# Performance work log

Measured on AMD Instinct MI355X. Metric: run time of the kernel, lower is better.

## Reference

```python
import math
import jax, jax.numpy as jnp
from jax import lax

D_MODEL = 1024
BATCH = 8
SEQ = 2048
DEPTH = 1
DEC_BATCH = 128
DEC_SEQ = 4

MIX_SSM = D_MODEL // 2
MIX_CONV = D_MODEL - MIX_SSM
SSM_GROUP_CH = 16
SSM_GROUPS = MIX_SSM // SSM_GROUP_CH
SSM_STATE = 64
CONV_K = 3
N_MEM = 256
XATTN_HEADS = 4
XATTN_HEAD_DIM = D_MODEL // XATTN_HEADS
D_FF = 256 * ((8 * D_MODEL // 3 + 255) // 256)
FFN_CONV_K = 3
EPS = 1e-6


F32 = jnp.float32


def rms_norm(x, g):
    xf = x.astype(F32)
    y = xf * lax.rsqrt(jnp.mean(xf * xf, axis=-1, keepdims=True) + EPS)
    return (y * g.astype(F32)).astype(x.dtype)


def causal_dwconv(x, w, prev):
    k = w.shape[0]
    t = x.shape[1]
    xp = jnp.concatenate([prev.astype(x.dtype), x], axis=1)
    y = xp[:, 0:t] * w[0]
    for j in range(1, k):
        y = y + xp[:, j:j + t] * w[j]
    return y, xp[:, t:]


def _complex_affine_combine(e1, e2):
    ar1, ai1, br1, bi1 = e1
    ar2, ai2, br2, bi2 = e2
    return (ar2 * ar1 - ai2 * ai1,
            ar2 * ai1 + ai2 * ar1,
            ar2 * br1 - ai2 * bi1 + br2,
            ar2 * bi1 + ai2 * br1 + bi2)


def s5_ssm(u, A_re, A_im, log_dt, B_re, B_im, C_re, C_im, D, s0):
    b, t, _ = u.shape
    G, P, N = SSM_GROUPS, SSM_GROUP_CH, SSM_STATE
    uf = u.astype(F32).reshape(b, t, G, P)
    dt = jnp.exp(log_dt.astype(F32))[:, None]
    lr = A_re.astype(F32)
    li = A_im.astype(F32)
    mag = jnp.exp(dt * lr)
    ph = dt * li
    ar = mag * jnp.cos(ph)
    ai = mag * jnp.sin(ph)
    den = lr * lr + li * li
    cr = ((ar - 1.0) * lr + ai * li) / den
    ci = (ai * lr - (ar - 1.0) * li) / den
    Br = B_re.astype(F32)
    Bi = B_im.astype(F32)
    bbr = cr[..., None] * Br - ci[..., None] * Bi
    bbi = cr[..., None] * Bi + ci[..., None] * Br
    bu_r = jnp.einsum('gnp,btgp->tbgn', bbr, uf)
    bu_i = jnp.einsum('gnp,btgp->tbgn', bbi, uf)
    a_r = jnp.broadcast_to(ar[None, None], (t, 1, G, N))
    a_i = jnp.broadcast_to(ai[None, None], (t, 1, G, N))
    acum_r, acum_i, s_r, s_i = lax.associative_scan(
        _complex_affine_combine, (a_r, a_i, bu_r, bu_i), axis=0)
    if s0 is not None:
        s0r = s0[0].astype(F32)[None]
        s0i = s0[1].astype(F32)[None]
        s_r, s_i = (s_r + acum_r * s0r - acum_i * s0i,
                    s_i + acum_r * s0i + acum_i * s0r)
    y = (jnp.einsum('gpn,tbgn->btgp', C_re.astype(F32), s_r)
         - jnp.einsum('gpn,tbgn->btgp', C_im.astype(F32), s_i)
         + D.astype(F32) * uf)
    return (y.reshape(b, t, MIX_SSM).astype(u.dtype),
            s_r[-1].astype(u.dtype), s_i[-1].astype(u.dtype))


def memory_kv(mem, g, w_k, w_v):
    b = mem.shape[0]
    m = rms_norm(mem, g)
    k = (m @ w_k).reshape(b, N_MEM, XATTN_HEADS, XATTN_HEAD_DIM)
    v = (m @ w_v).reshape(b, N_MEM, XATTN_HEADS, XATTN_HEAD_DIM)
    return k, v


def cross_attention(h, k, v, w_q, w_xo):
    b, t, _ = h.shape
    q = (h @ w_q).reshape(b, t, XATTN_HEADS, XATTN_HEAD_DIM)
    s = jnp.einsum('bthd,bmhd->bhtm', q, k.astype(q.dtype)).astype(F32) * (XATTN_HEAD_DIM ** -0.5)
    pr = jax.nn.softmax(s, axis=-1).astype(h.dtype)
    o = jnp.einsum('bhtm,bmhd->bthd', pr, v.astype(h.dtype)).reshape(b, t, XATTN_HEADS * XATTN_HEAD_DIM)
    return o @ w_xo


def decoder_layer(x, mem_k, mem_v, prev, p):
    b = x.shape[0]
    if prev is None:
        s0 = None
        conv_prev = jnp.zeros((b, CONV_K - 1, MIX_CONV), x.dtype)
        ffn_prev = jnp.zeros((b, FFN_CONV_K - 1, D_FF), x.dtype)
    else:
        s0 = (prev[0], prev[1])
        conv_prev, ffn_prev = prev[2], prev[3]

    h = rms_norm(x, p['norm_mix'])
    z = h @ p['w_in']
    u, xin, bg, cg = jnp.split(z, [MIX_SSM, MIX_SSM + MIX_CONV, MIX_SSM + 2 * MIX_CONV], axis=-1)
    y_ssm, s_re, s_im = s5_ssm(u, p['ssm_A_re'], p['ssm_A_im'], p['ssm_log_dt'], p['ssm_B_re'],
                               p['ssm_B_im'], p['ssm_C_re'], p['ssm_C_im'], p['ssm_D'], s0)
    y_ssm = jax.nn.gelu(y_ssm)
    y_ssm = y_ssm * jax.nn.sigmoid(y_ssm @ p['w_glu'] + p['b_glu'])
    conv_y, conv_buf = causal_dwconv(cg * xin, p['conv_w'], conv_prev)
    y_conv = bg * conv_y
    mixed = jnp.concatenate([rms_norm(y_ssm, p['norm_ssm_out']),
                             rms_norm(y_conv, p['norm_conv_out'])], axis=-1)
    x = x + mixed @ p['w_out']

    x = x + cross_attention(rms_norm(x, p['norm_xattn']), mem_k, mem_v, p['w_q'], p['w_xo'])

    h = rms_norm(x, p['norm_ffn'])
    a, ffn_buf = causal_dwconv(h @ p['w_up'], p['ffn_conv_w'], ffn_prev)
    x = x + (jax.nn.gelu(a) * (h @ p['w_gate'])) @ p['w_down']
    return x, (s_re, s_im, conv_buf, ffn_buf)


def setup_inputs(seed: int = 0) -> dict:
    key = jax.random.key(seed)
    ks = iter(jax.random.split(key, 48))
    L, D = DEPTH, D_MODEL
    G, N, P = SSM_GROUPS, SSM_STATE, SSM_GROUP_CH

    def nrm(shape, scale):
        return scale * jax.random.normal(next(ks), shape, F32)

    def gain(shape):
        return 1.0 + nrm(shape, 0.02)

    n_idx = jnp.arange(N, dtype=F32)
    return {
        "x_prompt": nrm((BATCH, SEQ, D), 1.0),
        "x_sample": nrm((DEC_BATCH, DEC_SEQ, D), 1.0),
        "mem_prompt": nrm((BATCH, N_MEM, D), 1.0),
        "cache_mem_k": nrm((L, DEC_BATCH, N_MEM, XATTN_HEADS, XATTN_HEAD_DIM), 1.0),
        "cache_mem_v": nrm((L, DEC_BATCH, N_MEM, XATTN_HEADS, XATTN_HEAD_DIM), 1.0),
        "state_ssm_re": nrm((L, DEC_BATCH, G, N), 0.1),
        "state_ssm_im": nrm((L, DEC_BATCH, G, N), 0.1),
        "state_conv": nrm((L, DEC_BATCH, CONV_K - 1, MIX_CONV), 1.0),
        "state_ffn_conv": nrm((L, DEC_BATCH, FFN_CONV_K - 1, D_FF), 1.0),
        "norm_mix": gain((L, D)),
        "w_in": nrm((L, D, MIX_SSM + 3 * MIX_CONV), D ** -0.5),
        "ssm_A_re": -0.5 + nrm((L, G, N), 0.01),
        "ssm_A_im": math.pi * n_idx + nrm((L, G, N), 0.01),
        "ssm_log_dt": jax.random.uniform(next(ks), (L, G), F32, math.log(1e-3), math.log(1e-1)),
        "ssm_B_re": nrm((L, G, N, P), (2 * P) ** -0.5),
        "ssm_B_im": nrm((L, G, N, P), (2 * P) ** -0.5),
        "ssm_C_re": nrm((L, G, P, N), (2 * N) ** -0.5),
        "ssm_C_im": nrm((L, G, P, N), (2 * N) ** -0.5),
        "ssm_D": nrm((L, G, P), 1.0),
        "w_glu": nrm((L, MIX_SSM, MIX_SSM), MIX_SSM ** -0.5),
        "b_glu": nrm((L, MIX_SSM), 0.02),
        "conv_w": nrm((L, CONV_K, MIX_CONV), CONV_K ** -0.5),
        "norm_ssm_out": gain((L, MIX_SSM)),
        "norm_conv_out": gain((L, MIX_CONV)),
        "w_out": nrm((L, D, D), D ** -0.5),
        "norm_xattn": gain((L, D)),
        "norm_mem": gain((L, D)),
        "w_q": nrm((L, D, XATTN_HEADS * XATTN_HEAD_DIM), D ** -0.5),
        "w_k": nrm((L, D, XATTN_HEADS * XATTN_HEAD_DIM), D ** -0.5),
        "w_v": nrm((L, D, XATTN_HEADS * XATTN_HEAD_DIM), D ** -0.5),
        "w_xo": nrm((L, XATTN_HEADS * XATTN_HEAD_DIM, D), D ** -0.5),
        "norm_ffn": gain((L, D)),
        "w_up": nrm((L, D, D_FF), D ** -0.5),
        "w_gate": nrm((L, D, D_FF), D ** -0.5),
        "ffn_conv_w": nrm((L, FFN_CONV_K, D_FF), FFN_CONV_K ** -0.5),
        "w_down": nrm((L, D_FF, D), D_FF ** -0.5),
        "norm_final": gain((D,)),
    }


def reference(x_prompt, x_sample, mem_prompt, cache_mem_k, cache_mem_v, state_ssm_re, state_ssm_im,
              state_conv, state_ffn_conv, norm_mix, w_in, ssm_A_re, ssm_A_im, ssm_log_dt, ssm_B_re,
              ssm_B_im, ssm_C_re, ssm_C_im, ssm_D, w_glu, b_glu, conv_w, norm_ssm_out, norm_conv_out,
              w_out, norm_xattn, norm_mem, w_q, w_k, w_v, w_xo, norm_ffn, w_up, w_gate, ffn_conv_w,
              w_down, norm_final):
    yp, ys = x_prompt, x_sample
    mk_p, mv_p, sre_p, sim_p, cb_p, fb_p = [], [], [], [], [], []
    sre_s, sim_s, cb_s, fb_s = [], [], [], []
    for l in range(DEPTH):
        p = dict(norm_mix=norm_mix[l], w_in=w_in[l], ssm_A_re=ssm_A_re[l], ssm_A_im=ssm_A_im[l],
                 ssm_log_dt=ssm_log_dt[l], ssm_B_re=ssm_B_re[l], ssm_B_im=ssm_B_im[l],
                 ssm_C_re=ssm_C_re[l], ssm_C_im=ssm_C_im[l], ssm_D=ssm_D[l], w_glu=w_glu[l],
                 b_glu=b_glu[l], conv_w=conv_w[l], norm_ssm_out=norm_ssm_out[l],
                 norm_conv_out=norm_conv_out[l], w_out=w_out[l], norm_xattn=norm_xattn[l],
                 w_q=w_q[l], w_xo=w_xo[l], norm_ffn=norm_ffn[l], w_up=w_up[l], w_gate=w_gate[l],
                 ffn_conv_w=ffn_conv_w[l], w_down=w_down[l])
        mk, mv = memory_kv(mem_prompt, norm_mem[l], w_k[l], w_v[l])
        yp, (a0, a1, a2, a3) = decoder_layer(yp, mk, mv, None, p)
        mk_p.append(mk); mv_p.append(mv)
        sre_p.append(a0); sim_p.append(a1); cb_p.append(a2); fb_p.append(a3)
        ys, (c0, c1, c2, c3) = decoder_layer(
            ys, cache_mem_k[l], cache_mem_v[l],
            (state_ssm_re[l], state_ssm_im[l], state_conv[l], state_ffn_conv[l]), p)
        sre_s.append(c0); sim_s.append(c1); cb_s.append(c2); fb_s.append(c3)
    yp = rms_norm(yp, norm_final)
    ys = rms_norm(ys, norm_final)
    return (yp, ys,
            jnp.stack(mk_p), jnp.stack(mv_p), jnp.stack(sre_p), jnp.stack(sim_p),
            jnp.stack(cb_p), jnp.stack(fb_p),
            jnp.stack(sre_s), jnp.stack(sim_s), jnp.stack(cb_s), jnp.stack(fb_s))
```

## Files before the change

kernel.hip:

```cpp
#include <hip/hip_runtime.h>
#include <hip/hip_cooperative_groups.h>
#include <cstdio>
#include <cstdint>
namespace cg = cooperative_groups;

#define LAS __attribute__((address_space(3)))
typedef unsigned short bf16_t;
typedef short bf16x8 __attribute__((ext_vector_type(8)));
typedef float f32x4 __attribute__((ext_vector_type(4)));
typedef float f32x2 __attribute__((ext_vector_type(2)));
typedef unsigned u32x4 __attribute__((ext_vector_type(4)));
typedef unsigned u32x2 __attribute__((ext_vector_type(2)));

constexpr int D = 1024, NP = 16384, NS = 512, MT = NP + NS;
constexpr int TP = 2048, TS = 4, BP = 8, BS = 128;
constexpr int NZ = 2048, MIX = 512, DFF = 2816, NUG = 2 * DFF;
constexpr int SG = 32, SP = 16, SN = 64, LCH = 64, NCH = TP / LCH;
constexpr int NMEM = 256, NH = 4, HD = 256;
constexpr float EPS = 1e-6f;
constexpr int NWAVES = 8, NTHREADS = 512;

constexpr size_t MiB = 1u << 20;
constexpr size_t WS_WIN = 0;
constexpr size_t WS_WKV = WS_WIN + 4 * MiB;
// ... 379 lines not shown
                f32x4 oa, ob;
#pragma unroll
                for (int e = 0; e < 4; ++e) { oa[e] = gelu_tanh(w0a[e] * p2a[e] + w1a[e] * p1a[e] + w2a[e] * ca[e]) * ga[e]; ob[e] = gelu_tanh(w0b[e] * p2b[e] + w1b[e] * p1b[e] + w2b[e] * cb[e]) * gb[e]; }
                *(u32x4*)(ACT + (size_t)row * DFF + ch0) = pack8(oa, ob);
                if (!sample) {
                    if ((u.pm & 7) == 7 && ai == 1 && wr == 1 && m == 3 && fr >= 14) { float* o = outFP + ((size_t)(u.pm >> 3) * 2 + (fr - 14)) * DFF + ch0; *(f32x4*)o = ca; *(f32x4*)(o + 4) = cb; }
                } else if ((fr & 3) >= 2) { float* o = outFS + ((size_t)((row - NP) >> 2) * 2 + ((fr & 3) - 2)) * DFF + ch0; *(f32x4*)o = ca; *(f32x4*)(o + 4) = cb; }
            }
        }
    }
};

#ifndef ONLY
#define ONLY -1
#endif
#define PH(k) (ONLY < 0 || ONLY == (k))
#define GSYNC() xcd_barrier(xb)
struct Args { const float* in[37]; float* out; unsigned char* ws; };

__device__ __forceinline__ void transpose_item(const float* W, int K, int N, bf16_t* WT, int row_off, LAS float* scr, int item, int lane, int remap = 0) {
    const int nblk = N / 32, kb = item / nblk, nb = item % nblk, k0 = 64 * kb, n0 = 32 * nb;
    if (remap) row_off = (n0 >> 7) * 256 + (n0 & 127) + (remap == 2 ? 128 : 0) - n0;
#pragma unroll 8
    for (int i = 0; i < 32; ++i) { const int kk = 2 * i + (lane >> 5); scr[kk * 33 + (lane & 31)] = W[(size_t)(k0 + kk) * N + n0 + (lane & 31)]; }
    asm volatile("s_waitcnt lgkmcnt(0)" ::: "memory");
    const int c = lane & 7;
#pragma unroll
    for (int j = 0; j < 4; ++j) { const int n = (lane >> 3) + 8 * j; const LAS float* s = scr + (8 * c) * 33 + n;
        u32x4 o; o.x = cvt_pk_bf16(s[0 * 33], s[1 * 33]); o.y = cvt_pk_bf16(s[2 * 33], s[3 * 33]); o.z = cvt_pk_bf16(s[4 * 33], s[5 * 33]); o.w = cvt_pk_bf16(s[6 * 33], s[7 * 33]);
        *(u32x4*)(WT + (size_t)(row_off + n0 + n) * K + k0 + 8 * c) = o; }
    asm volatile("s_waitcnt lgkmcnt(0)" ::: "memory");
}

__device__ __forceinline__ void add_parts(float* xrow, const float* part, int nparts, size_t pstride, int lane) {
    f32x4* xr = (f32x4*)xrow + lane; f32x4 v[4];
#pragma unroll
    for (int j = 0; j < 4; ++j) v[j] = xr[64 * j];
    for (int k = 0; k < nparts; ++k) { const f32x4* pr = (const f32x4*)(part + (size_t)k * pstride) + lane;
#pragma unroll
        for (int j = 0; j < 4; ++j) v[j] += pr[64 * j]; }
#pragma unroll
    for (int j = 0; j < 4; ++j) xr[64 * j] = v[j];
}
__device__ __forceinline__ void rms_row_bf16(const float* xrow, const float* g, bf16_t* orow, int lane) {
    const f32x4* xr = (const f32x4*)xrow + lane; f32x4 v[4]; float s = 0.f;
#pragma unroll
    for (int j = 0; j < 4; ++j) { v[j] = xr[64 * j]; s += (v[j][0] * v[j][0] + v[j][1] * v[j][1]) + (v[j][2] * v[j][2] + v[j][3] * v[j][3]); }
    const float rstd = 1.0f / sqrtf(wave_sum(s) * (1.0f / D) + EPS);
    u32x2* o8 = (u32x2*)orow + lane;
#pragma unroll
    for (int j = 0; j < 4; ++j) { const f32x4 gg = ((const f32x4*)g)[lane + 64 * j]; u32x2 w; w.x = cvt_pk_bf16(v[j][0] * rstd * gg[0], v[j][1] * rstd * gg[1]); w.y = cvt_pk_bf16(v[j][2] * rstd * gg[2], v[j][3] * rstd * gg[3]); o8[64 * j] = w; }
}
__device__ __forceinline__ void rms_row_f32(const float* xrow, const float* g, float* orow, int lane) {
    const f32x4* xr = (const f32x4*)xrow + lane; f32x4 v[4]; float s = 0.f;
#pragma unroll
    for (int j = 0; j < 4; ++j) { v[j] = xr[64 * j]; s += (v[j][0] * v[j][0] + v[j][1] * v[j][1]) + (v[j][2] * v[j][2] + v[j][3] * v[j][3]); }
    const float rstd = 1.0f / sqrtf(wave_sum(s) * (1.0f / D) + EPS);
#pragma unroll
    for (int j = 0; j < 4; ++j) { const f32x4 gg = ((const f32x4*)g)[lane + 64 * j]; ((f32x4*)orow)[lane + 64 * j] = v[j] * rstd * gg; }
}

__device__ __forceinline__ float treduce16(float (&v)[16], int lane) {
    { const bool hi = lane & 32;
#pragma unroll
      for (int i = 0; i < 8; ++i) { const float send = hi ? v[i] : v[i + 8], keep = hi ? v[i + 8] : v[i]; v[i] = keep + __shfl_xor(send, 32); } }
    { const bool hi = lane & 16;
// ... 203 lines not shown
    asm volatile("" : "+s"(t));
    return (const float*)t[k];
}
__global__ void __launch_bounds__(NTHREADS, 2) hymba_fwd(Args args) {
    extern __shared__ __attribute__((aligned(16))) unsigned char lds_raw[];
    LAS unsigned char* lds = (LAS unsigned char*)lds_raw;
    cg::grid_group grid = cg::this_grid();
    const int tid = threadIdx.x, lane = tid & 63, wave = __builtin_amdgcn_readfirstlane(tid >> 6);
    const int G = gridDim.x, bx = blockIdx.x;
    const int gw = bx * NWAVES + wave, NGW = G * NWAVES;
#define IN(k) ld_in(k)
    unsigned char* ws = (unsigned char*)ld_in(38); float* out = (float*)ld_in(37);
    unsigned* barw = (unsigned*)(ws + WS_CTL);
    volatile LAS unsigned* bst = (volatile LAS unsigned*)(lds + XCH_OFF + 8192);
    if (bx == 0) for (int i = tid; i < XCD_BAR_WORDS; i += NTHREADS) barw[i] = 0u;
    if (tid < 2) bst[tid] = 0u;
    bf16_t* WIN = (bf16_t*)(ws + WS_WIN); bf16_t* WKV = (bf16_t*)(ws + WS_WKV); bf16_t* WGLU = (bf16_t*)(ws + WS_WGLU); bf16_t* WOUT = (bf16_t*)(ws + WS_WOUT);
    bf16_t* WQ = (bf16_t*)(ws + WS_WQ); bf16_t* WXO = (bf16_t*)(ws + WS_WXO); bf16_t* WUG = (bf16_t*)(ws + WS_WUG); bf16_t* WDN = (bf16_t*)(ws + WS_WDN);
    bf16_t* H = (bf16_t*)(ws + WS_H); float* X = (float*)(ws + WS_X);
    bf16_t* Z = (bf16_t*)(ws + WS_Z); bf16_t* YG = (bf16_t*)(ws + WS_YG); float* YS = (float*)(ws + WS_YS); bf16_t* MIXN = (bf16_t*)(ws + WS_MIXN);
    bf16_t* Q = (bf16_t*)(ws + WS_Q); bf16_t* PR = (bf16_t*)(ws + WS_PR); bf16_t* O = (bf16_t*)(ws + WS_O);
    bf16_t* MN = (bf16_t*)(ws + WS_MN); bf16_t* KB = (bf16_t*)(ws + WS_KB); bf16_t* VT = (bf16_t*)(ws + WS_VT);
    float* SE = (float*)(ws + WS_SE); float* SI = (float*)(ws + WS_SI); float* BB = (float*)(ws + WS_BB); float* AT = (float*)(ws + WS_AT);
    float* PART = (float*)(ws + WS_PART); float* SSQ = (float*)(ws + WS_SSQ);
    bf16_t* BTR = (bf16_t*)(ws + WS_BTR); bf16_t* BTI = (bf16_t*)(ws + WS_BTI); bf16_t* CT = (bf16_t*)(ws + WS_CT);
    bf16_t* UG = (bf16_t*)(ws + WS_UG); bf16_t* ACT = (bf16_t*)(ws + WS_ACT);

    if (PH(0)) {
        const float* x_prompt = IN(0); const float* x_sample = IN(1); const float* mem_prompt = IN(2); const float* norm_mix = IN(9); const float* w_in = IN(10);
        const float* C_re = IN(16); const float* C_im = IN(17);
        const float* A_re = IN(11); const float* A_im = IN(12); const float* log_dt = IN(13); const float* B_re = IN(14); const float* B_im = IN(15);
        const float* w_glu = IN(19); const float* w_out = IN(24); const float* norm_mem = IN(26); const float* w_q = IN(27); const float* w_k = IN(28); const float* w_v = IN(29); const float* w_xo = IN(30);
        const float* w_up = IN(32); const float* w_gate = IN(33); const float* w_down = IN(35);
        LAS float* scr = (LAS float*)(lds + wave * 16384);
        constexpr int I_IN = 16 * 64, I_D = 16 * 32, I_GLU = 8 * 16, I_UP = 16 * 88, I_DN = 44 * 32;
        constexpr int NITEMS = I_IN + 5 * I_D + I_GLU + 2 * I_UP + I_DN;
        for (int it = gw; it < NITEMS; it += NGW) {
            int r = it;
            if (r < I_IN) { transpose_item(w_in, D, NZ, WIN, 0, scr, r, lane); continue; } r -= I_IN;
            if (r < I_D) { transpose_item(w_k, D, D, WKV, 0, scr, r, lane); continue; } r -= I_D;
            if (r < I_D) { transpose_item(w_v, D, D, WKV, D, scr, r, lane); continue; } r -= I_D;
            if (r < I_D) { transpose_item(w_out, D, D, WOUT, 0, scr, r, lane); continue; } r -= I_D;
            if (r < I_D) { transpose_item(w_q, D, D, WQ, 0, scr, r, lane); continue; } r -= I_D;
            if (r < I_D) { transpose_item(w_xo, D, D, WXO, 0, scr, r, lane); continue; } r -= I_D;
            if (r < I_GLU) { transpose_item(w_glu, MIX, MIX, WGLU, 0, scr, r, lane); continue; } r -= I_GLU;
            if (r < I_UP) { transpose_item(w_up, D, DFF, WUG, 0, scr, r, lane, 1); continue; } r -= I_UP;
            if (r < I_UP) { transpose_item(w_gate, D, DFF, WUG, 0, scr, r, lane, 2); continue; } r -= I_UP;
            transpose_item(w_down, DFF, D, WDN, 0, scr, r, lane);
        }
        for (int m = gw; m < MT; m += NGW) rms_row_bf16(m < NP ? x_prompt + (size_t)m * D : x_sample + (size_t)(m - NP) * D, norm_mix, H + (size_t)m * D, lane);
        for (int m = gw; m < BP * NMEM; m += NGW) rms_row_bf16(mem_prompt + (size_t)m * D, norm_mem, MN + (size_t)m * D, lane);
        for (size_t i = (size_t)bx * NTHREADS + tid; i < (size_t)NS * D / 4; i += (size_t)G * NTHREADS) { ((f32x4*)(X + (size_t)NP * D))[i] = ((const f32x4*)x_sample)[i]; }
        for (int i = bx * NTHREADS + tid; i < 2 * NP; i += G * NTHREADS) SSQ[i] = 0.f;
        const int gt = bx * NTHREADS + tid;
        if (gt < SG * SN) {
            const int g = gt / SN;
            const float dt = expf(log_dt[g]), lr = A_re[gt], li = A_im[gt];
            const float mag = expf(dt * lr), ph = dt * li;
            double th = (double)ph * (1.0 / 1024.0), t2 = th * th;
            double c = 1.0 - t2 * (0.5 - t2 * (1.0 / 24.0 - t2 * (1.0 / 720.0)));
            double s = th * (1.0 - t2 * (1.0 / 6.0 - t2 * (1.0 / 120.0 - t2 * (1.0 / 5040.0))));
#pragma unroll 1
            for (int k = 0; k < 10; ++k) { const double c2 = c * c - s * s, s2 = 2.0 * c * s; c = c2; s = s2; }
            const float ar = mag * (float)c, ai = mag * (float)s;
            const float den = lr * lr + li * li;
            const float cr = ((ar - 1.0f) * lr + ai * li) / den, ci = (ai * lr - (ar - 1.0f) * li) / den;
#pragma unroll
            for (int p = 0; p < 16; ++p) { const float br = B_re[(size_t)gt * SP + p], bi = B_im[(size_t)gt * SP + p];
                const float bbr = cr * br - ci * bi, bbi = cr * bi + ci * br;
                BB[(size_t)gt * 32 + p] = bbr; BB[(size_t)gt * 32 + 16 + p] = bbi;
                BTR[(size_t)gt * 16 + p] = (bf16_t)(cvt_pk_bf16(bbr, 0.f) & 0xffff); BTI[(size_t)gt * 16 + p] = (bf16_t)(cvt_pk_bf16(bbi, 0.f) & 0xffff); }
            float pr = ar, pi = ai;
#pragma unroll 1
            for (int k = 0; k < 6; ++k) { const float r2 = pr * pr - pi * pi, i2 = 2.0f * pr * pi; pr = r2; pi = i2; }
            *(f32x4*)(AT + (size_t)gt * 4) = (f32x4){ar, ai, pr, pi};
        }
        if (gt < SG * SP * SN) {
            const float cre = C_re[gt], cim = C_im[gt];
            ((unsigned*)CT)[gt] = cvt_pk_bf16(cre, -cim);
        }
    }
    grid.sync();
    const XcdBarrier xb = xcd_barrier_post(barw, bst);

    if (PH(1)) {
        Sched2 S{G, bx, MT / 256, NZ / 256, 16, BP, 8, 16, 1, 0, (const char*)H, (const char*)WIN, (const char*)MN, (const char*)WKV, (size_t)256 * D * 2, (size_t)256 * D * 2};
        EpiP1 E{Z, out + O_MK, out + O_MV, KB, VT};
        pg8::gemm_phase(lds, D, D, S, E);
    }
    GSYNC();

    if (PH(2)) {
        const float* st_re = IN(5); const float* st_im = IN(6); const float* st_conv = IN(7); const float* C_re = IN(16); const float* C_im = IN(17); const float* Dssm = IN(18); const float* conv_w = IN(21); const float* norm_conv = IN(23);
        {
            SsmTab T; int gcur = -1;
            for (int task = gw; task < BP * SG * NCH; task += NGW) {
                const int c = task % NCH, g = (task / NCH) % SG, b = task / (NCH * SG);
                if (g != gcur) { ssm_load_tab(T, g, BTR, BTI, CT, AT, Dssm, lane, false); gcur = g; }
                float sr = 0.f, si = 0.f;
#ifdef OLD_PASS1
                ssm_tile<false>(Z + (size_t)(b * TP + c * LCH) * NZ + g * SP, LCH, sr, si, BB, AT, C_re, C_im, Dssm, g, nullptr, lane);
#else
                ssm_chunk<false>(lds + wave * 16384, Z + (size_t)(b * TP + c * LCH) * NZ + g * SP, sr, si, T, nullptr, lane);
#endif
                float* e = SE + ((size_t)(b * SG + g) * NCH + c) * 128; e[lane] = sr; e[64 + lane] = si;
            }
        }
        for (int task = gw; task < BS * SG; task += NGW) {
            const int b = task % BS, g = task / BS;
            float sr = st_re[(size_t)(b * SG + g) * SN + lane], si = st_im[(size_t)(b * SG + g) * SN + lane];
            ssm_tile<true>(Z + (size_t)(NP + b * TS) * NZ + g * SP, TS, sr, si, BB, AT, C_re, C_im, Dssm, g, YG + (size_t)(NP + b * TS) * MIX, lane);
            out[O_SRS + (size_t)(b * SG + g) * SN + lane] = sr; out[O_SIS + (size_t)(b * SG + g) * SN + lane] = si;
        }
        for (int r = gw; r < MT; r += NGW) {
            int b, t; const float* prev; float* cout; int T;
            if (r < NP) { b = r / TP; t = r % TP; prev = nullptr; cout = out + O_CP + (size_t)b * 2 * MIX; T = TP; }
            else { const int rs = r - NP; b = rs / TS; t = rs % TS; prev = st_conv + (size_t)b * 2 * MIX; cout = out + O_CS + (size_t)b * 2 * MIX; T = TS; }
            const int c0 = lane * 8;
            float p[3][8];
#pragma unroll
            for (int k = 0; k < 3; ++k) {
                const int tt = t - k;
                if (tt >= 0) { const bf16_t* zr = Z + (size_t)(r - k) * NZ; const u32x4 xi = *(const u32x4*)(zr + MIX + c0), cgv = *(const u32x4*)(zr + 3 * MIX + c0);
                    p[k][0] = bf_lo(xi.x) * bf_lo(cgv.x); p[k][1] = bf_hi(xi.x) * bf_hi(cgv.x); p[k][2] = bf_lo(xi.y) * bf_lo(cgv.y); p[k][3] = bf_hi(xi.y) * bf_hi(cgv.y);
                    p[k][4] = bf_lo(xi.z) * bf_lo(cgv.z); p[k][5] = bf_hi(xi.z) * bf_hi(cgv.z); p[k][6] = bf_lo(xi.w) * bf_lo(cgv.w); p[k][7] = bf_hi(xi.w) * bf_hi(cgv.w); }
                else if (prev) { const float* pp = prev + (size_t)(2 + tt) * MIX + c0; const f32x4 a = *(const f32x4*)pp, bq = *(const f32x4*)(pp + 4);
                    p[k][0] = a[0]; p[k][1] = a[1]; p[k][2] = a[2]; p[k][3] = a[3]; p[k][4] = bq[0]; p[k][5] = bq[1]; p[k][6] = bq[2]; p[k][7] = bq[3]; }
                else {
#pragma unroll
                    for (int j = 0; j < 8; ++j) p[k][j] = 0.f; }
            }
            const u32x4 bgv = *(const u32x4*)(Z + (size_t)r * NZ + 2 * MIX + c0);
            float bg[8] = {bf_lo(bgv.x), bf_hi(bgv.x), bf_lo(bgv.y), bf_hi(bgv.y), bf_lo(bgv.z), bf_hi(bgv.z), bf_lo(bgv.w), bf_hi(bgv.w)};
            float y[8]; float ss = 0.f;
#pragma unroll
            for (int j = 0; j < 8; ++j) { const float w0 = conv_w[c0 + j], w1 = conv_w[MIX + c0 + j], w2 = conv_w[2 * MIX + c0 + j];
                y[j] = bg[j] * (w0 * p[2][j] + w1 * p[1][j] + w2 * p[0][j]); ss += y[j] * y[j]; }
            const float rstd = 1.0f / sqrtf(wave_sum(ss) * (1.0f / MIX) + EPS);
            const f32x4 g0 = *(const f32x4*)(norm_conv + c0), g1 = *(const f32x4*)(norm_conv + c0 + 4);
            u32x4 w; w.x = cvt_pk_bf16(y[0] * rstd * g0[0], y[1] * rstd * g0[1]); w.y = cvt_pk_bf16(y[2] * rstd * g0[2], y[3] * rstd * g0[3]);
            w.z = cvt_pk_bf16(y[4] * rstd * g1[0], y[5] * rstd * g1[1]); w.w = cvt_pk_bf16(y[6] * rstd * g1[2], y[7] * rstd * g1[3]);
            *(u32x4*)(MIXN + (size_t)r * D + MIX + c0) = w;
            if (t >= T - 2) { float* co = cout + (size_t)(t - (T - 2)) * MIX + c0; *(f32x4*)co = (f32x4){p[0][0], p[0][1], p[0][2], p[0][3]}; *(f32x4*)(co + 4) = (f32x4){p[0][4], p[0][5], p[0][6], p[0][7]}; }
        }
    }
    GSYNC();

    if (PH(3)) {
        for (int task = gw; task < BP * SG; task += NGW) {
            const int g = task % SG, b = task / SG;
            const f32x4 at = *(const f32x4*)(AT + (size_t)(g * SN + lane) * 4); const float aLr = at[2], aLi = at[3];
            float sr = 0.f, si = 0.f;
            for (int c = 0; c < NCH; ++c) {
                float* sip = SI + ((size_t)(b * SG + g) * NCH + c) * 128; sip[lane] = sr; sip[64 + lane] = si;
                const float* e = SE + ((size_t)(b * SG + g) * NCH + c) * 128; const float er = e[lane], ei = e[64 + lane];
                const float nr = aLr * sr - aLi * si + er, ni = aLr * si + aLi * sr + ei; sr = nr; si = ni;
            }
            out[O_SRP + (size_t)(b * SG + g) * SN + lane] = sr; out[O_SIP + (size_t)(b * SG + g) * SN + lane] = si;
        }
    }
    GSYNC();

    if (PH(4)) {
        const float* C_re = IN(16); const float* C_im = IN(17); const float* Dssm = IN(18);
        SsmTab T; int gcur = -1;
        for (int task = gw; task < BP * SG * NCH; task += NGW) {
            const int c = task % NCH, g = (task / NCH) % SG, b = task / (NCH * SG);
            if (g != gcur) { ssm_load_tab(T, g, BTR, BTI, CT, AT, Dssm, lane, true); gcur = g; }
            const float* sip = SI + ((size_t)(b * SG + g) * NCH + c) * 128; float sr = sip[lane], si = sip[64 + lane];
#ifdef OLD_PASS2
            ssm_tile<true>(Z + (size_t)(b * TP + c * LCH) * NZ + g * SP, LCH, sr, si, BB, AT, C_re, C_im, Dssm, g, YG + (size_t)(b * TP + c * LCH) * MIX, lane);
#else
            ssm_chunk<true>(lds + wave * 16384, Z + (size_t)(b * TP + c * LCH) * NZ + g * SP, sr, si, T, YG + (size_t)(b * TP + c * LCH) * MIX + g * SP, lane);
#endif
        }
    }
    GSYNC();

    if (PH(5)) {
        const float* b_glu = IN(20);
        Sched2 S{G, bx, MT / 256, MIX / 256, 8, 0, 0, 4, 1, 0, (const char*)YG, (const char*)WGLU, nullptr, nullptr, (size_t)256 * MIX * 2, (size_t)256 * MIX * 2};
        EpiGlu E{YG, b_glu, YS};
        pg8::gemm_phase(lds, MIX, MIX, S, E);
    }
    GSYNC();

    if (PH(6)) {
        const float* norm_ssm = IN(22);
        for (int r = gw; r < MT; r += NGW) {
            const f32x4* yr = (const f32x4*)(YS + (size_t)r * MIX) + lane; const f32x4 a = yr[0], b = yr[64];
            const float ss = (a[0] * a[0] + a[1] * a[1]) + (a[2] * a[2] + a[3] * a[3]) + (b[0] * b[0] + b[1] * b[1]) + (b[2] * b[2] + b[3] * b[3]);
            const float rstd = 1.0f / sqrtf(wave_sum(ss) * (1.0f / MIX) + EPS);
            const f32x4 ga = ((const f32x4*)norm_ssm)[lane], gb = ((const f32x4*)norm_ssm)[lane + 64];
            u32x2 w0, w1; w0.x = cvt_pk_bf16(a[0] * rstd * ga[0], a[1] * rstd * ga[1]); w0.y = cvt_pk_bf16(a[2] * rstd * ga[2], a[3] * rstd * ga[3]);
            w1.x = cvt_pk_bf16(b[0] * rstd * gb[0], b[1] * rstd * gb[1]); w1.y = cvt_pk_bf16(b[2] * rstd * gb[2], b[3] * rstd * gb[3]);
            u32x2* o8 = (u32x2*)(MIXN + (size_t)r * D) + lane; o8[0] = w0; o8[64] = w1;
        }
    }
    GSYNC();

    if (PH(7)) {
        const float* x_prompt = IN(0);
        Sched2 S{G, bx, NP / 256, D / 256, 16, NS / 256, D / 256, 4, 4, NP / 256, (const char*)MIXN, (const char*)WOUT, (const char*)MIXN, (const char*)WOUT, (size_t)256 * D * 2, (size_t)256 * D * 2};
        EpiRes E{x_prompt, X, PART, 1, H, IN(25), SSQ};
        pg8::gemm_phase(lds, D, D, S, E);
    }
    GSYNC();

    if (PH(8)) for (int m = NP + gw; m < MT; m += NGW) { add_parts(X + (size_t)m * D, PART + (size_t)(m - NP) * D, 4, (size_t)NS * D, lane); rms_row_bf16(X + (size_t)m * D, IN(25), H + (size_t)m * D, lane); }
    GSYNC();

    if (PH(9)) {
        Sched2 S{G, bx, NP / 256, D / 256, 16, NS / 256, D / 256, 4, 4, NP / 256, (const char*)H, (const char*)WQ, (const char*)H, (const char*)WQ, (size_t)256 * D * 2, (size_t)256 * D * 2};
        EpiQ E{Q, PART, SSQ};
        pg8::gemm_phase(lds, D, D, S, E);
    }
    GSYNC();

    if (PH(10)) {
        const float* cache_k = IN(3); const float* cache_v = IN(4);
        struct SchedQK { int G, c; const char* Q; const char* KB;
            __device__ __forceinline__ bool next(int i, Unit& u) const { const int L = i * G + c; if (L >= 64 * NH) return false; pg8::order_map(L, 64, NH, u.pm, u.pn); u.kind = 0; u.nt = 4; u.ks = 0;
                u.A = Q + ((size_t)u.pm * 256 * D + (size_t)u.pn * HD) * 2; u.B = KB + ((size_t)(u.pm >> 3) * NMEM * D + (size_t)u.pn * HD) * 2; return true; } };
        SchedQK S{G, bx, (const char*)Q, (const char*)KB};
        EpiSoftmax E{PR, lds};
#ifndef NO_QK
        pg8::gemm_phase(lds, D, D, S, E);
#endif

#ifndef NO_SATT
        LAS float* sc = (LAS float*)lds;
        LAS float* pr = (LAS float*)(lds + 4096);
        LAS float* po = (LAS float*)(lds + 8192);
        for (int unit = bx; unit < BS * NH; unit += G) {
            const int b = unit / NH, h = unit % NH;
            float q[4][4];
#pragma unroll
            for (int qi = 0; qi < 4; ++qi) { const float* qp = PART + (size_t)(b * TS + qi) * D + h * HD + 4 * lane; const f32x4 w = (*(const f32x4*)qp + *(const f32x4*)(qp + (size_t)NS * D)) + (*(const f32x4*)(qp + (size_t)2 * NS * D) + *(const f32x4*)(qp + (size_t)3 * NS * D)); q[qi][0] = w[0]; q[qi][1] = w[1]; q[qi][2] = w[2]; q[qi][3] = w[3]; }
            const float* kbase = cache_k + ((size_t)(b * NMEM) * NH + h) * HD + 4 * lane;
            const float* vbase = cache_v + ((size_t)(b * NMEM) * NH + h) * HD + 4 * lane;
#pragma unroll 1
            for (int blk = 0; blk < 2; ++blk) {
                const int key0 = wave * 32 + blk * 16;
                float v[64];
#pragma unroll
                for (int k = 0; k < 16; ++k) { const f32x4 kv = *(const f32x4*)(kbase + (size_t)(key0 + k) * NH * HD);
#pragma unroll
                    for (int qi = 0; qi < 4; ++qi) v[k * 4 + qi] = (kv[0] * q[qi][0] + kv[1] * q[qi][1]) + (kv[2] * q[qi][2] + kv[3] * q[qi][3]); }
                const float s = treduce64(v, lane);
                sc[(lane & 3) * 256 + key0 + (lane >> 2)] = s;
            }
            __syncthreads();
            {
                const int qi = lane & 3, kb = lane >> 2; float sv[16]; float mx = -3.0e38f;
#pragma unroll
                for (int j = 0; j < 16; ++j) { sv[j] = sc[qi * 256 + kb + 16 * j]; mx = fmaxf(mx, sv[j]); }
                mx = fmaxf(mx, __shfl_xor(mx, 4)); mx = fmaxf(mx, __shfl_xor(mx, 8)); mx = fmaxf(mx, __shfl_xor(mx, 16)); mx = fmaxf(mx, __shfl_xor(mx, 32));
                float sum = 0.f;
#pragma unroll
                for (int j = 0; j < 16; ++j) { sv[j] = fast_exp(sv[j] - mx); sum += sv[j]; }
                sum += __shfl_xor(sum, 4); sum += __shfl_xor(sum, 8); sum += __shfl_xor(sum, 16); sum += __shfl_xor(sum, 32);
                const float inv = 1.0f / sum;
                if (wave == 0) {
#pragma unroll
                    for (int j = 0; j < 16; ++j) pr[qi * 256 + kb + 16 * j] = sv[j] * inv; }
            }
            __syncthreads();
            {
                float o[4][4];
#pragma unroll
                for (int qi = 0; qi < 4; ++qi) { o[qi][0] = 0.f; o[qi][1] = 0.f; o[qi][2] = 0.f; o[qi][3] = 0.f; }
#pragma unroll 8
                for (int k = 0; k < 32; ++k) { const int key = wave * 32 + k; const f32x4 vv = *(const f32x4*)(vbase + (size_t)key * NH * HD);
#pragma unroll
                    for (int qi = 0; qi < 4; ++qi) { const float pp = pr[qi * 256 + key]; o[qi][0] = fmaf(pp, vv[0], o[qi][0]); o[qi][1] = fmaf(pp, vv[1], o[qi][1]); o[qi][2] = fmaf(pp, vv[2], o[qi][2]); o[qi][3] = fmaf(pp, vv[3], o[qi][3]); } }
#pragma unroll
                for (int qi = 0; qi < 4; ++qi) *(LAS f32x4*)(po + (wave * 4 + qi) * 256 + 4 * lane) = (f32x4){o[qi][0], o[qi][1], o[qi][2], o[qi][3]};
            }
            __syncthreads();
            {
                const int idx = tid * 2, qi = idx >> 8, d = idx & 255; float a0 = 0.f, a1 = 0.f;
#pragma unroll
                for (int w = 0; w < 8; ++w) { const f32x2 t2 = *(LAS f32x2*)(po + (w * 4 + qi) * 256 + d); a0 += t2[0]; a1 += t2[1]; }
                *(unsigned*)(O + (size_t)(NP + b * TS + qi) * D + h * HD + d) = cvt_pk_bf16(a0, a1);
            }
        }
#endif
    }
    GSYNC();

    if (PH(11)) {
        struct SchedPV { int G, c; const char* PR; const char* VT;
            __device__ __forceinline__ bool next(int i, Unit& u) const { const int L = i * G + c; if (L >= 64 * NH) return false; pg8::order_map(L, 64, NH, u.pm, u.pn); u.kind = 0; u.nt = 4; u.ks = 0;
                u.A = PR + (size_t)(u.pm * NH + u.pn) * 256 * 256 * 2; u.B = VT + (size_t)((u.pm >> 3) * NH + u.pn) * HD * NMEM * 2; return true; } };
        SchedPV S{G, bx, (const char*)PR, (const char*)VT};
        EpiBf E{O, D, 1.0f, nullptr};
        pg8::gemm_phase(lds, NMEM, NMEM, S, E);
    }
    GSYNC();

    if (PH(12)) {
        Sched2 S{G, bx, NP / 256, D / 256, 16, NS / 256, D / 256, 4, 4, NP / 256, (const char*)O, (const char*)WXO, (const char*)O, (const char*)WXO, (size_t)256 * D * 2, (size_t)256 * D * 2};
        EpiRes E{nullptr, X, PART, 0, H, IN(31), SSQ + NP};
        pg8::gemm_phase(lds, D, D, S, E);
    }
    GSYNC();

    if (PH(13)) for (int m = NP + gw; m < MT; m += NGW) { add_parts(X + (size_t)m * D, PART + (size_t)(m - NP) * D, 4, (size_t)NS * D, lane); rms_row_bf16(X + (size_t)m * D, IN(31), H + (size_t)m * D, lane); }
    GSYNC();

    if (PH(14)) {
        Sched2 S{G, bx, MT / 256, NUG / 256, 16, 0, 0, 4, 1, 0, (const char*)H, (const char*)WUG, nullptr, nullptr, (size_t)256 * D * 2, (size_t)256 * D * 2};
        EpiFfn E{ACT, H, WUG, IN(34), IN(8), out + O_FP, out + O_FS, SSQ + NP, lds};
        pg8::gemm_phase(lds, D, D, S, E);
    }
    GSYNC();

    if (PH(16)) {
        Sched2 S{G, bx, NP / 256, D / 256, DFF / 64, NS / 256, D / 256, 4, DFF / 256, NP / 256, (const char*)ACT, (const char*)WDN, (const char*)ACT, (const char*)WDN, (size_t)256 * DFF * 2, (size_t)256 * DFF * 2};
        EpiRes E{nullptr, X, PART, 0, nullptr, nullptr, nullptr};
        pg8::gemm_phase(lds, DFF, DFF, S, E);
    }
    GSYNC();

    if (PH(17)) for (int m = gw; m < MT; m += NGW) { if (m >= NP) add_parts(X + (size_t)m * D, PART + (size_t)(m - NP) * D, DFF / 256, (size_t)NS * D, lane); rms_row_f32(X + (size_t)m * D, IN(36), out + (size_t)m * D, lane); }
}

extern "C" void kernel_launch(void* const* d_in, const int* in_sizes, int n_in, void* d_out, int out_size, void* d_ws, size_t ws_size, hipStream_t stream) {
    static int grid = 0;
    if (grid == 0) {
// ... 19 lines not shown
```

Before: 1.106 ms.

## Remove grid syncs by fusing SSM prefix scan and PV GEMM into neighbours

Weight transposes now use direct vectorized global loads without an LDS staging tile, and larger work items are scheduled first. RMSNorm processes two rows per wave. The short-conv pass gives each wave a contiguous run of rows so the previous two C*xin rows stay in registers and are not reloaded. The separate chunk-state scan phase is removed: each SSM chunk task recomputes its own prefix from the chunk end-states, and the PV GEMM moves into the attention phase. Together these drop two grid-wide barriers, at the cost of redundant prefix work (quadratic in chunk count) in the SSM pass.

```diff
diff --git a/kernel.hip b/kernel.hip
--- a/kernel.hip
+++ b/kernel.hip
@@ -435,6 +435,38 @@
     asm volatile("s_waitcnt lgkmcnt(0)" ::: "memory");
 }
 
+
+__device__ __forceinline__ void transpose_item2(const float* W, int K, int N, bf16_t* WT, int row_off, int item, int lane, int remap) {
+    const int nblk = N / 256, kb = item / nblk, nb = item % nblk, k0 = 32 * kb, n = 256 * nb + 4 * lane;
+    const int rowb = remap ? ((n >> 7) * 256 + (n & 127) + (remap == 2 ? 128 : 0)) : (row_off + n);
+    const float* src = W + (size_t)k0 * N + n;
+    bf16_t* dst = WT + (size_t)rowb * K + k0;
+#pragma unroll
+    for (int sblk = 0; sblk < 4; ++sblk) {
+        f32x4 v[8];
+#pragma unroll
+        for (int i = 0; i < 8; ++i) v[i] = *(const f32x4*)(src + (size_t)(8 * sblk + i) * N);
+#pragma unroll
+        for (int j = 0; j < 4; ++j) { u32x4 o; o.x = cvt_pk_bf16(v[0][j], v[1][j]); o.y = cvt_pk_bf16(v[2][j], v[3][j]); o.z = cvt_pk_bf16(v[4][j], v[5][j]); o.w = cvt_pk_bf16(v[6][j], v[7][j]);
+            *(u32x4*)(dst + (size_t)j * K + 8 * sblk) = o; }
+    }
+}
+__device__ __forceinline__ void rms_row2_bf16(const float* xa, const float* xb, const float* g, bf16_t* oa, bf16_t* ob, int lane) {
+    const f32x4* pa = (const f32x4*)xa + lane; const f32x4* pb = (const f32x4*)xb + lane; f32x4 va[4], vb[4]; float sa = 0.f, sb = 0.f;
+#pragma unroll
+    for (int j = 0; j < 4; ++j) { va[j] = pa[64 * j]; vb[j] = pb[64 * j]; }
+#pragma unroll
+    for (int j = 0; j < 4; ++j) { sa += (va[j][0] * va[j][0] + va[j][1] * va[j][1]) + (va[j][2] * va[j][2] + va[j][3] * va[j][3]); sb += (vb[j][0] * vb[j][0] + vb[j][1] * vb[j][1]) + (vb[j][2] * vb[j][2] + vb[j][3] * vb[j][3]); }
+#pragma unroll
+    for (int o = 1; o < 64; o <<= 1) { sa += __shfl_xor(sa, o); sb += __shfl_xor(sb, o); }
+    const float ra = 1.0f / sqrtf(sa * (1.0f / D) + EPS), rb = 1.0f / sqrtf(sb * (1.0f / D) + EPS);
+    u32x2* qa = (u32x2*)oa + lane; u32x2* qb = (u32x2*)ob + lane;
+#pragma unroll
+    for (int j = 0; j < 4; ++j) { const f32x4 gg = ((const f32x4*)g)[lane + 64 * j]; u32x2 w;
+        w.x = cvt_pk_bf16(va[j][0] * ra * gg[0], va[j][1] * ra * gg[1]); w.y = cvt_pk_bf16(va[j][2] * ra * gg[2], va[j][3] * ra * gg[3]); qa[64 * j] = w;
+        w.x = cvt_pk_bf16(vb[j][0] * rb * gg[0], vb[j][1] * rb * gg[1]); w.y = cvt_pk_bf16(vb[j][2] * rb * gg[2], vb[j][3] * rb * gg[3]); qb[64 * j] = w; }
+}
+
 __device__ __forceinline__ void add_parts(float* xrow, const float* part, int nparts, size_t pstride, int lane) {
     f32x4* xr = (f32x4*)xrow + lane; f32x4 v[4];
 #pragma unroll
@@ -704,24 +736,26 @@
         const float* A_re = IN(11); const float* A_im = IN(12); const float* log_dt = IN(13); const float* B_re = IN(14); const float* B_im = IN(15);
         const float* w_glu = IN(19); const float* w_out = IN(24); const float* norm_mem = IN(26); const float* w_q = IN(27); const float* w_k = IN(28); const float* w_v = IN(29); const float* w_xo = IN(30);
         const float* w_up = IN(32); const float* w_gate = IN(33); const float* w_down = IN(35);
-        LAS float* scr = (LAS float*)(lds + wave * 16384);
-        constexpr int I_IN = 16 * 64, I_D = 16 * 32, I_GLU = 8 * 16, I_UP = 16 * 88, I_DN = 44 * 32;
-        constexpr int NITEMS = I_IN + 5 * I_D + I_GLU + 2 * I_UP + I_DN;
+        constexpr int J_IN = 32 * 8, J_D = 32 * 4, J_GLU = 16 * 2, J_UP = 32 * 11, J_DN = 88 * 4;
+        constexpr int NITEMS = J_IN + 5 * J_D + J_GLU + 2 * J_UP + J_DN;
         for (int it = gw; it < NITEMS; it += NGW) {
             int r = it;
-            if (r < I_IN) { transpose_item(w_in, D, NZ, WIN, 0, scr, r, lane); continue; } r -= I_IN;
-            if (r < I_D) { transpose_item(w_k, D, D, WKV, 0, scr, r, lane); continue; } r -= I_D;
-            if (r < I_D) { transpose_item(w_v, D, D, WKV, D, scr, r, lane); continue; } r -= I_D;
-            if (r < I_D) { transpose_item(w_out, D, D, WOUT, 0, scr, r, lane); continue; } r -= I_D;
-            if (r < I_D) { transpose_item(w_q, D, D, WQ, 0, scr, r, lane); continue; } r -= I_D;
-            if (r < I_D) { transpose_item(w_xo, D, D, WXO, 0, scr, r, lane); continue; } r -= I_D;
-            if (r < I_GLU) { transpose_item(w_glu, MIX, MIX, WGLU, 0, scr, r, lane); continue; } r -= I_GLU;
-            if (r < I_UP) { transpose_item(w_up, D, DFF, WUG, 0, scr, r, lane, 1); continue; } r -= I_UP;
-            if (r < I_UP) { transpose_item(w_gate, D, DFF, WUG, 0, scr, r, lane, 2); continue; } r -= I_UP;
-            transpose_item(w_down, DFF, D, WDN, 0, scr, r, lane);
-        }
-        for (int m = gw; m < MT; m += NGW) rms_row_bf16(m < NP ? x_prompt + (size_t)m * D : x_sample + (size_t)(m - NP) * D, norm_mix, H + (size_t)m * D, lane);
-        for (int m = gw; m < BP * NMEM; m += NGW) rms_row_bf16(mem_prompt + (size_t)m * D, norm_mem, MN + (size_t)m * D, lane);
+            if (r < J_UP) { transpose_item2(w_up, D, DFF, WUG, 0, r, lane, 1); continue; } r -= J_UP;
+            if (r < J_UP) { transpose_item2(w_gate, D, DFF, WUG, 0, r, lane, 2); continue; } r -= J_UP;
+            if (r < J_DN) { transpose_item2(w_down, DFF, D, WDN, 0, r, lane, 0); continue; } r -= J_DN;
+            if (r < J_IN) { transpose_item2(w_in, D, NZ, WIN, 0, r, lane, 0); continue; } r -= J_IN;
+            if (r < J_D) { transpose_item2(w_k, D, D, WKV, 0, r, lane, 0); continue; } r -= J_D;
+            if (r < J_D) { transpose_item2(w_v, D, D, WKV, D, r, lane, 0); continue; } r -= J_D;
+            if (r < J_D) { transpose_item2(w_out, D, D, WOUT, 0, r, lane, 0); continue; } r -= J_D;
+            if (r < J_D) { transpose_item2(w_q, D, D, WQ, 0, r, lane, 0); continue; } r -= J_D;
+            if (r < J_D) { transpose_item2(w_xo, D, D, WXO, 0, r, lane, 0); continue; } r -= J_D;
+            transpose_item2(w_glu, MIX, MIX, WGLU, 0, r, lane, 0);
+        }
+        for (int m = 2 * gw; m < MT; m += 2 * NGW) {
+            const float* xa = m < NP ? x_prompt + (size_t)m * D : x_sample + (size_t)(m - NP) * D;
+            rms_row2_bf16(xa, xa + D, norm_mix, H + (size_t)m * D, H + (size_t)(m + 1) * D, lane);
+        }
+        for (int m = 2 * gw; m < BP * NMEM; m += 2 * NGW) rms_row2_bf16(mem_prompt + (size_t)m * D, mem_prompt + (size_t)(m + 1) * D, norm_mem, MN + (size_t)m * D, MN + (size_t)(m + 1) * D, lane);
         for (size_t i = (size_t)bx * NTHREADS + tid; i < (size_t)NS * D / 4; i += (size_t)G * NTHREADS) { ((f32x4*)(X + (size_t)NP * D))[i] = ((const f32x4*)x_sample)[i]; }
         for (int i = bx * NTHREADS + tid; i < 2 * NP; i += G * NTHREADS) SSQ[i] = 0.f;
         const int gt = bx * NTHREADS + tid;
@@ -784,66 +818,65 @@
             ssm_tile<true>(Z + (size_t)(NP + b * TS) * NZ + g * SP, TS, sr, si, BB, AT, C_re, C_im, Dssm, g, YG + (size_t)(NP + b * TS) * MIX, lane);
             out[O_SRS + (size_t)(b * SG + g) * SN + lane] = sr; out[O_SIS + (size_t)(b * SG + g) * SN + lane] = si;
         }
-        for (int r = gw; r < MT; r += NGW) {
-            int b, t; const float* prev; float* cout; int T;
-            if (r < NP) { b = r / TP; t = r % TP; prev = nullptr; cout = out + O_CP + (size_t)b * 2 * MIX; T = TP; }
-            else { const int rs = r - NP; b = rs / TS; t = rs % TS; prev = st_conv + (size_t)b * 2 * MIX; cout = out + O_CS + (size_t)b * 2 * MIX; T = TS; }
+        {
+            constexpr int RW = 9;
             const int c0 = lane * 8;
-            float p[3][8];
-#pragma unroll
-            for (int k = 0; k < 3; ++k) {
-                const int tt = t - k;
-                if (tt >= 0) { const bf16_t* zr = Z + (size_t)(r - k) * NZ; const u32x4 xi = *(const u32x4*)(zr + MIX + c0), cgv = *(const u32x4*)(zr + 3 * MIX + c0);
-                    p[k][0] = bf_lo(xi.x) * bf_lo(cgv.x); p[k][1] = bf_hi(xi.x) * bf_hi(cgv.x); p[k][2] = bf_lo(xi.y) * bf_lo(cgv.y); p[k][3] = bf_hi(xi.y) * bf_hi(cgv.y);
-                    p[k][4] = bf_lo(xi.z) * bf_lo(cgv.z); p[k][5] = bf_hi(xi.z) * bf_hi(cgv.z); p[k][6] = bf_lo(xi.w) * bf_lo(cgv.w); p[k][7] = bf_hi(xi.w) * bf_hi(cgv.w); }
-                else if (prev) { const float* pp = prev + (size_t)(2 + tt) * MIX + c0; const f32x4 a = *(const f32x4*)pp, bq = *(const f32x4*)(pp + 4);
-                    p[k][0] = a[0]; p[k][1] = a[1]; p[k][2] = a[2]; p[k][3] = a[3]; p[k][4] = bq[0]; p[k][5] = bq[1]; p[k][6] = bq[2]; p[k][7] = bq[3]; }
+            float cw0[8], cw1[8], cw2[8], gn[8];
+#pragma unroll
+            for (int j = 0; j < 8; ++j) { cw0[j] = conv_w[c0 + j]; cw1[j] = conv_w[MIX + c0 + j]; cw2[j] = conv_w[2 * MIX + c0 + j]; gn[j] = norm_conv[c0 + j]; }
+            const int r0 = gw * RW, r1 = (r0 + RW < MT) ? r0 + RW : MT;
+            float p1[8], p2[8];
+#pragma unroll
+            for (int j = 0; j < 8; ++j) { p1[j] = 0.f; p2[j] = 0.f; }
+            auto load_p = [&](int rr, float (&pp)[8]) { const bf16_t* zr = Z + (size_t)rr * NZ; const u32x4 xi = *(const u32x4*)(zr + MIX + c0), cgv = *(const u32x4*)(zr + 3 * MIX + c0);
+                pp[0] = bf_lo(xi.x) * bf_lo(cgv.x); pp[1] = bf_hi(xi.x) * bf_hi(cgv.x); pp[2] = bf_lo(xi.y) * bf_lo(cgv.y); pp[3] = bf_hi(xi.y) * bf_hi(cgv.y);
+                pp[4] = bf_lo(xi.z) * bf_lo(cgv.z); pp[5] = bf_hi(xi.z) * bf_hi(cgv.z); pp[6] = bf_lo(xi.w) * bf_lo(cgv.w); pp[7] = bf_hi(xi.w) * bf_hi(cgv.w); };
+            if (r0 < MT) { if (r0 >= 1) load_p(r0 - 1, p1); if (r0 >= 2) load_p(r0 - 2, p2); }
+            for (int r = r0; r < r1; ++r) {
+                int b, t; const float* prev; float* cout; int T;
+                if (r < NP) { b = r / TP; t = r % TP; prev = nullptr; cout = out + O_CP + (size_t)b * 2 * MIX; T = TP; }
+                else { const int rs = r - NP; b = rs / TS; t = rs % TS; prev = st_conv + (size_t)b * 2 * MIX; cout = out + O_CS + (size_t)b * 2 * MIX; T = TS; }
+                float p0[8]; load_p(r, p0);
+                const u32x4 bgv = *(const u32x4*)(Z + (size_t)r * NZ + 2 * MIX + c0);
+                const float bg[8] = {bf_lo(bgv.x), bf_hi(bgv.x), bf_lo(bgv.y), bf_hi(bgv.y), bf_lo(bgv.z), bf_hi(bgv.z), bf_lo(bgv.w), bf_hi(bgv.w)};
+                float q1[8], q2[8];
+                if (t < 2 && prev) { const float* pa = prev + (size_t)MIX + c0; const float* pb = prev + c0;
+                    const f32x4 a0 = *(const f32x4*)pa, a1 = *(const f32x4*)(pa + 4), b0 = *(const f32x4*)pb, b1 = *(const f32x4*)(pb + 4);
+#pragma unroll
+                    for (int j = 0; j < 8; ++j) { const float s1 = j < 4 ? a0[j & 3] : a1[j & 3], s0 = j < 4 ? b0[j & 3] : b1[j & 3];
+                        q1[j] = t >= 1 ? p1[j] : s1; q2[j] = t == 0 ? s0 : s1; } }
                 else {
 #pragma unroll
-                    for (int j = 0; j < 8; ++j) p[k][j] = 0.f; }
-            }
-            const u32x4 bgv = *(const u32x4*)(Z + (size_t)r * NZ + 2 * MIX + c0);
-            float bg[8] = {bf_lo(bgv.x), bf_hi(bgv.x), bf_lo(bgv.y), bf_hi(bgv.y), bf_lo(bgv.z), bf_hi(bgv.z), bf_lo(bgv.w), bf_hi(bgv.w)};
-            float y[8]; float ss = 0.f;
-#pragma unroll
-            for (int j = 0; j < 8; ++j) { const float w0 = conv_w[c0 + j], w1 = conv_w[MIX + c0 + j], w2 = conv_w[2 * MIX + c0 + j];
-                y[j] = bg[j] * (w0 * p[2][j] + w1 * p[1][j] + w2 * p[0][j]); ss += y[j] * y[j]; }
-            const float rstd = 1.0f / sqrtf(wave_sum(ss) * (1.0f / MIX) + EPS);
-            const f32x4 g0 = *(const f32x4*)(norm_conv + c0), g1 = *(const f32x4*)(norm_conv + c0 + 4);
-            u32x4 w; w.x = cvt_pk_bf16(y[0] * rstd * g0[0], y[1] * rstd * g0[1]); w.y = cvt_pk_bf16(y[2] * rstd * g0[2], y[3] * rstd * g0[3]);
-            w.z = cvt_pk_bf16(y[4] * rstd * g1[0], y[5] * rstd * g1[1]); w.w = cvt_pk_bf16(y[6] * rstd * g1[2], y[7] * rstd * g1[3]);
-            *(u32x4*)(MIXN + (size_t)r * D + MIX + c0) = w;
-            if (t >= T - 2) { float* co = cout + (size_t)(t - (T - 2)) * MIX + c0; *(f32x4*)co = (f32x4){p[0][0], p[0][1], p[0][2], p[0][3]}; *(f32x4*)(co + 4) = (f32x4){p[0][4], p[0][5], p[0][6], p[0][7]}; }
-        }
-    }
-    GSYNC();
-
-    if (PH(3)) {
-        for (int task = gw; task < BP * SG; task += NGW) {
-            const int g = task % SG, b = task / SG;
-            const f32x4 at = *(const f32x4*)(AT + (size_t)(g * SN + lane) * 4); const float aLr = at[2], aLi = at[3];
-            float sr = 0.f, si = 0.f;
-            for (int c = 0; c < NCH; ++c) {
-                float* sip = SI + ((size_t)(b * SG + g) * NCH + c) * 128; sip[lane] = sr; sip[64 + lane] = si;
-                const float* e = SE + ((size_t)(b * SG + g) * NCH + c) * 128; const float er = e[lane], ei = e[64 + lane];
-                const float nr = aLr * sr - aLi * si + er, ni = aLr * si + aLi * sr + ei; sr = nr; si = ni;
-            }
-            out[O_SRP + (size_t)(b * SG + g) * SN + lane] = sr; out[O_SIP + (size_t)(b * SG + g) * SN + lane] = si;
+                    for (int j = 0; j < 8; ++j) { q1[j] = t >= 1 ? p1[j] : 0.f; q2[j] = t >= 2 ? p2[j] : 0.f; } }
+                float y[8]; float ss = 0.f;
+#pragma unroll
+                for (int j = 0; j < 8; ++j) { y[j] = bg[j] * (cw0[j] * q2[j] + cw1[j] * q1[j] + cw2[j] * p0[j]); ss += y[j] * y[j]; }
+                const float rstd = 1.0f / sqrtf(wave_sum(ss) * (1.0f / MIX) + EPS);
+                u32x4 w; w.x = cvt_pk_bf16(y[0] * rstd * gn[0], y[1] * rstd * gn[1]); w.y = cvt_pk_bf16(y[2] * rstd * gn[2], y[3] * rstd * gn[3]);
+                w.z = cvt_pk_bf16(y[4] * rstd * gn[4], y[5] * rstd * gn[5]); w.w = cvt_pk_bf16(y[6] * rstd * gn[6], y[7] * rstd * gn[7]);
+                *(u32x4*)(MIXN + (size_t)r * D + MIX + c0) = w;
+                if (t >= T - 2) { float* co = cout + (size_t)(t - (T - 2)) * MIX + c0; *(f32x4*)co = (f32x4){p0[0], p0[1], p0[2], p0[3]}; *(f32x4*)(co + 4) = (f32x4){p0[4], p0[5], p0[6], p0[7]}; }
+#pragma unroll
+                for (int j = 0; j < 8; ++j) { p2[j] = p1[j]; p1[j] = p0[j]; }
+            }
         }
     }
     GSYNC();
 
     if (PH(4)) {
         const float* C_re = IN(16); const float* C_im = IN(17); const float* Dssm = IN(18);
-        SsmTab T; int gcur = -1;
+        SsmTab T; int gcur = -1; float aLr = 0.f, aLi = 0.f;
         for (int task = gw; task < BP * SG * NCH; task += NGW) {
             const int c = task % NCH, g = (task / NCH) % SG, b = task / (NCH * SG);
-            if (g != gcur) { ssm_load_tab(T, g, BTR, BTI, CT, AT, Dssm, lane, true); gcur = g; }
-            const float* sip = SI + ((size_t)(b * SG + g) * NCH + c) * 128; float sr = sip[lane], si = sip[64 + lane];
+            if (g != gcur) { ssm_load_tab(T, g, BTR, BTI, CT, AT, Dssm, lane, true); gcur = g; const f32x4 at = *(const f32x4*)(AT + (size_t)(g * SN + lane) * 4); aLr = at[2]; aLi = at[3]; }
+            float sr = 0.f, si = 0.f;
+            { const float* e = SE + ((size_t)(b * SG + g) * NCH) * 128;
+              for (int cc = 0; cc < c; ++cc) { const float er = e[cc * 128 + lane], ei = e[cc * 128 + 64 + lane]; const float nr = aLr * sr - aLi * si + er, ni = aLr * si + aLi * sr + ei; sr = nr; si = ni; } }
 #ifdef OLD_PASS2
             ssm_tile<true>(Z + (size_t)(b * TP + c * LCH) * NZ + g * SP, LCH, sr, si, BB, AT, C_re, C_im, Dssm, g, YG + (size_t)(b * TP + c * LCH) * MIX, lane);
 #else
             ssm_chunk<true>(lds + wave * 16384, Z + (size_t)(b * TP + c * LCH) * NZ + g * SP, sr, si, T, YG + (size_t)(b * TP + c * LCH) * MIX + g * SP, lane);
+            if (c == NCH - 1) { out[O_SRP + (size_t)(b * SG + g) * SN + lane] = sr; out[O_SIP + (size_t)(b * SG + g) * SN + lane] = si; }
 #endif
         }
     }
@@ -900,6 +933,14 @@
         pg8::gemm_phase(lds, D, D, S, E);
 #endif
 
+        {
+        struct SchedPV { int G, c; const char* PR; const char* VT;
+            __device__ __forceinline__ bool next(int i, Unit& u) const { const int L = i * G + c; if (L >= 64 * NH) return false; pg8::order_map(L, 64, NH, u.pm, u.pn); u.kind = 0; u.nt = 4; u.ks = 0;
+                u.A = PR + (size_t)(u.pm * NH + u.pn) * 256 * 256 * 2; u.B = VT + (size_t)((u.pm >> 3) * NH + u.pn) * HD * NMEM * 2; return true; } };
+        SchedPV S{G, bx, (const char*)PR, (const char*)VT};
+        EpiBf E{O, D, 1.0f, nullptr};
+        pg8::gemm_phase(lds, NMEM, NMEM, S, E);
+        }
 #ifndef NO_SATT
         LAS float* sc = (LAS float*)lds;
         LAS float* pr = (LAS float*)(lds + 4096);
@@ -958,16 +999,6 @@
             }
         }
 #endif
-    }
-    GSYNC();
-
-    if (PH(11)) {
-        struct SchedPV { int G, c; const char* PR; const char* VT;
-            __device__ __forceinline__ bool next(int i, Unit& u) const { const int L = i * G + c; if (L >= 64 * NH) return false; pg8::order_map(L, 64, NH, u.pm, u.pn); u.kind = 0; u.nt = 4; u.ks = 0;
-                u.A = PR + (size_t)(u.pm * NH + u.pn) * 256 * 256 * 2; u.B = VT + (size_t)((u.pm >> 3) * NH + u.pn) * HD * NMEM * 2; return true; } };
-        SchedPV S{G, bx, (const char*)PR, (const char*)VT};
-        EpiBf E{O, D, 1.0f, nullptr};
-        pg8::gemm_phase(lds, NMEM, NMEM, S, E);
     }
     GSYNC();
 
```

Result: faster. 1.081 ms (-2.3%).
